# Optimization experiments

Measured on AMD Instinct MI355X. Metric: run time of the kernel, lower is better.

## Reference

```python
import math
import jax
import jax.numpy as jnp
from jax import lax
import numpy as np

D_MODEL = 1024
BATCH = 32
SEQ = 256
DEPTH = 2
DEC_BATCH = 4
DEC_SEQ = 4096
PAST_LEN = 256

GRID_W = 64
D_MIX = D_MODEL
SSM_WIDTH = D_MIX // 4
SSM_CH_PER_GROUP = 16
SSM_GROUPS = SSM_WIDTH // SSM_CH_PER_GROUP
SSM_STATE = 64
NA_WIDTH = D_MIX // 2
NA_HEAD_DIM = 64
NA_HEADS = NA_WIDTH // NA_HEAD_DIM
NA_MAX_ROWS = 8
NA_COLS = 16
GM_WIDTH = D_MIX - SSM_WIDTH - NA_WIDTH
GM_GROUPS = 4
GM_CHUNK = 128
D_FF = 2816
N_MOD = 9
IN_COLS = SSM_WIDTH + 3 * NA_WIDTH + 2 * GM_WIDTH
IN_SPLITS = (SSM_WIDTH, SSM_WIDTH + NA_WIDTH, SSM_WIDTH + 2 * NA_WIDTH, SSM_WIDTH + 3 * NA_WIDTH)
ATTN_Q_BLOCK = 128
RMS_EPS = 1e-6
LN_EPS = 1e-5
NEG_INF = -1e30


def rmsnorm(x, g):
    x32 = x.astype(jnp.float32)
    y = x32 * lax.rsqrt(jnp.mean(x32 * x32, axis=-1, keepdims=True) + RMS_EPS)
    return (y * g.astype(jnp.float32)).astype(x.dtype)


def layernorm(x):
    x32 = x.astype(jnp.float32)
    xc = x32 - jnp.mean(x32, axis=-1, keepdims=True)
    var = jnp.mean(xc * xc, axis=-1, keepdims=True)
    return (xc * lax.rsqrt(var + LN_EPS)).astype(x.dtype)


def modulate(h, shift, scale):
    return h * (1.0 + scale) + shift


def swiglu_ffn(h, w_in, w_out):
    gate, up = jnp.split(h @ w_in, 2, axis=-1)
    return (jax.nn.silu(gate) * up) @ w_out


def adaln(cond, w_ada, b_ada):
    mod = jax.nn.silu(cond) @ w_ada + b_ada
    return mod.reshape(cond.shape[0], N_MOD, D_MODEL)


def _linear_recurrence(e1, e2):
    a1, b1 = e1
    a2, b2 = e2
    return a1 * a2, a2 * b1 + b2


def ssm_mixer(x_ssm, lp, init_state):
    f32 = jnp.float32
    b_, seq_len, _ = x_ssm.shape
    u = x_ssm.astype(f32).reshape(b_, seq_len, SSM_GROUPS, SSM_CH_PER_GROUP)
    uc = u.astype(jnp.complex64)
    y = lp['ssm_d'].astype(f32).reshape(SSM_GROUPS, SSM_CH_PER_GROUP) * u
    finals = []
    for d in range(2):
        reverse = d == 1
        lam = lax.complex(lp['ssm_lambda_re'][d].astype(f32), lp['ssm_lambda_im'][d].astype(f32))
        dt = jnp.exp(lp['ssm_log_dt'][d].astype(f32))[:, None]
        lbar = jnp.exp(lam * dt)
        b_mat = lax.complex(lp['ssm_b_re'][d].astype(f32), lp['ssm_b_im'][d].astype(f32))
        bbar = ((lbar - 1.0) / lam)[..., None] * b_mat
        c_mat = lax.complex(lp['ssm_c_re'][d].astype(f32), lp['ssm_c_im'][d].astype(f32))
        bu = jnp.einsum('gpc,blgc->blgp', bbar, uc)
        if init_state is not None:
            s0 = lax.complex(init_state[:, d, ..., 0].astype(f32), init_state[:, d, ..., 1].astype(f32))
            edge = seq_len - 1 if reverse else 0
            bu = bu.at[:, edge].add(lbar * s0)
        a = jnp.broadcast_to(lbar, bu.shape)
        _, s = lax.associative_scan(_linear_recurrence, (a, bu), axis=1, reverse=reverse)
        y = y + jnp.real(jnp.einsum('gcp,blgp->blgc', c_mat, s))
        if init_state is None:
            fin = s[:, 0] if reverse else s[:, seq_len - 1]
            finals.append(jnp.stack([jnp.real(fin), jnp.imag(fin)], axis=-1))
    y = jax.nn.gelu(y.reshape(b_, seq_len, SSM_WIDTH))
    y = y * jax.nn.sigmoid(y @ lp['ssm_glu_w'].astype(f32) + lp['ssm_glu_b'].astype(f32))
    final_state = jnp.stack(finals, axis=1) if init_state is None else None
    return y.astype(x_ssm.dtype), final_state


def dense_attention(q, k, v):
    b_, s_len, h_, dh = q.shape
    nb = s_len // ATTN_Q_BLOCK
    qb = jnp.moveaxis(q.reshape(b_, nb, ATTN_Q_BLOCK, h_, dh), 1, 0)
    scale = dh ** -0.5

    def block(qi):
        s = jnp.einsum('bqhd,bkhd->bhqk', qi, k).astype(jnp.float32) * scale
        p = jax.nn.softmax(s, axis=-1).astype(v.dtype)
        return jnp.einsum('bhqk,bkhd->bqhd', p, v)

    out = lax.map(block, qb)
    return jnp.moveaxis(out, 0, 1).reshape(b_, s_len, h_ * dh)


def neighbourhood_attention(q, k, v, k_ctx, v_ctx, rpb):
    b_, seq_len, h_, dh = q.shape
    rows = seq_len // GRID_W
    kh = min(NA_MAX_ROWS, rows)
    kw = NA_COLS
    kb = 2 * kw
    nb = GRID_W // kw
    qcol = np.arange(GRID_W).reshape(nb, kw)
    kc0 = np.clip(np.arange(nb) * kw - kw // 2, 0, GRID_W - kb)
    kcol = kc0[:, None] + np.arange(kb)[None, :]
    cs = np.clip(qcol - kw // 2, 0, GRID_W - kw)
    win = (kcol[:, None, :] >= cs[:, :, None]) & (kcol[:, None, :] < cs[:, :, None] + kw)
    dc = np.clip(kcol[:, None, :] - qcol[:, :, None], -(kw - 1), kw - 1) + (kw - 1)
    bias_c = rpb[:, :, dc]
    q_g = q.reshape(b_, rows, GRID_W, h_, dh)
    k_g = k.reshape(b_, rows, GRID_W, h_, dh)
    v_g = v.reshape(b_, rows, GRID_W, h_, dh)
    scale = dh ** -0.5

    def row_block(r):
        rs = jnp.clip(r - kh // 2, 0, rows - kh)
        k_blk = lax.dynamic_slice_in_dim(k_g, rs, kh, axis=1)[:, :, kcol]
        v_blk = lax.dynamic_slice_in_dim(v_g, rs, kh, axis=1)[:, :, kcol]
        q_r = lax.dynamic_index_in_dim(q_g, r, axis=1, keepdims=False).reshape(b_, nb, kw, h_, dh)
        s_win = jnp.einsum('bnqhd,bknchd->bhnqkc', q_r, k_blk).astype(jnp.float32) * scale
        dr = rs + jnp.arange(kh) - r + (NA_MAX_ROWS - 1)
        bias = jnp.transpose(jnp.take(bias_c, dr, axis=1), (0, 2, 3, 1, 4))
        s_win = jnp.where(win[None, None, :, :, None, :], s_win + bias[None].astype(jnp.float32), NEG_INF)
        s_ctx = jnp.einsum('bnqhd,bkhd->bhnqk', q_r, k_ctx).astype(jnp.float32) * scale
        logits = jnp.concatenate([s_win.reshape(b_, h_, nb, kw, kh * kb), s_ctx], axis=-1)
        p = jax.nn.softmax(logits, axis=-1).astype(v.dtype)
        p_win = p[..., :kh * kb].reshape(b_, h_, nb, kw, kh, kb)
        p_ctx = p[..., kh * kb:]
        o = jnp.einsum('bhnqkc,bknchd->bnqhd', p_win, v_blk) + jnp.einsum('bhnqk,bkhd->bnqhd', p_ctx, v_ctx)
        return o.reshape(b_, GRID_W, h_, dh)

    out = lax.map(row_block, jnp.arange(rows))
    return jnp.moveaxis(out, 0, 1).reshape(b_, seq_len, h_ * dh)


def spatial_gating(uv, ws, bs):
    b_, seq_len, _ = uv.shape
    u, v = jnp.split(jax.nn.gelu(uv), 2, axis=-1)
    v = layernorm(v)
    vc = v.reshape(b_, seq_len // GM_CHUNK, GM_CHUNK, GM_GROUPS, GM_WIDTH // GM_GROUPS)
    sp = jnp.einsum('gij,bnjgc->bnigc', ws, vc) + jnp.transpose(bs)[:, :, None]
    return u * sp.reshape(b_, seq_len, GM_WIDTH)


def token_mixing(h, lp, ctx_kv, ssm_init):
    b_, seq_len, _ = h.shape
    x_ssm, q, k, v, uv = jnp.split(h @ lp['w_in'], IN_SPLITS, axis=-1)
    y_ssm, ssm_final = ssm_mixer(x_ssm, lp, ssm_init)
    q = rmsnorm(q.reshape(b_, seq_len, NA_HEADS, NA_HEAD_DIM), lp['na_q_norm'])
    k = rmsnorm(k.reshape(b_, seq_len, NA_HEADS, NA_HEAD_DIM), lp['na_k_norm'])
    v = v.reshape(b_, seq_len, NA_HEADS, NA_HEAD_DIM)
    if ctx_kv is None:
        y_na = dense_attention(q, k, v)
    else:
        y_na = neighbourhood_attention(q, k, v, ctx_kv[0], ctx_kv[1], lp['na_rpb'])
    y_gm = spatial_gating(uv, lp['gm_ws'], lp['gm_bs'])
    out = jnp.concatenate([y_ssm, y_na, y_gm], axis=-1) @ lp['w_out']
    ctx_state = (k, v, ssm_final) if ctx_kv is None else None
    return out, ctx_state


def trunk_layer(x, mod, lp, ctx_kv, ssm_init):
    mod = mod.astype(x.dtype)
    sh1, sc1, g1, sh2, sc2, g2, sh3, sc3, g3 = [mod[:, i][:, None, :] for i in range(N_MOD)]
    h = modulate(rmsnorm(x, lp['norm_ffn1']), sh1, sc1)
    x = x + 0.5 * g1 * swiglu_ffn(h, lp['ffn1_w_in'], lp['ffn1_w_out'])
    h = modulate(rmsnorm(x, lp['norm_mix']), sh2, sc2)
    mix, ctx_state = token_mixing(h, lp, ctx_kv, ssm_init)
    x = x + g2 * mix
    h = modulate(rmsnorm(x, lp['norm_ffn2']), sh3, sc3)
    x = x + 0.5 * g3 * swiglu_ffn(h, lp['ffn2_w_in'], lp['ffn2_w_out'])
    return x, ctx_state


def setup_inputs(seed: int = 0) -> dict:
    key = jax.random.key(seed)
    ks = jax.random.split(key, 40)
    f32 = jnp.float32

    def nrm(k, shape, scale):
        return jax.random.normal(k, shape, f32) * scale

    def gain(k, shape):
        return 1.0 + 0.01 * jax.random.normal(k, shape, f32)

    ssm_shape = (DEPTH, 2, SSM_GROUPS, SSM_STATE)
    n_idx = jnp.arange(SSM_STATE, dtype=f32)
    return {
        'x_prompt': nrm(ks[0], (BATCH, SEQ, D_MODEL), 1.0),
        'x_sample': nrm(ks[1], (DEC_BATCH, DEC_SEQ, D_MODEL), 1.0),
        'c': nrm(ks[2], (DEC_BATCH, D_MODEL), 1.0),
        'cache_k': nrm(ks[3], (DEC_BATCH, DEPTH, PAST_LEN, NA_HEADS, NA_HEAD_DIM), 1.0),
        'cache_v': nrm(ks[4], (DEC_BATCH, DEPTH, PAST_LEN, NA_HEADS, NA_HEAD_DIM), 1.0),
        'state_ssm': nrm(ks[5], (DEC_BATCH, DEPTH, 2, SSM_GROUPS, SSM_STATE, 2), 0.1),
        'c_ctx': nrm(ks[6], (D_MODEL,), 1.0),
        'w_ada': nrm(ks[7], (DEPTH, D_MODEL, N_MOD * D_MODEL), 0.02),
        'b_ada': nrm(ks[8], (DEPTH, N_MOD * D_MODEL), 0.02),
        'norm_ffn1': gain(ks[9], (DEPTH, D_MODEL)),
        'ffn1_w_in': nrm(ks[10], (DEPTH, D_MODEL, 2 * D_FF), D_MODEL ** -0.5),
        'ffn1_w_out': nrm(ks[11], (DEPTH, D_FF, D_MODEL), D_FF ** -0.5),
        'norm_mix': gain(ks[12], (DEPTH, D_MODEL)),
        'w_in': nrm(ks[13], (DEPTH, D_MODEL, IN_COLS), D_MODEL ** -0.5),
        'w_out': nrm(ks[14], (DEPTH, D_MIX, D_MODEL), D_MIX ** -0.5),
        'ssm_lambda_re': -0.5 + nrm(ks[15], ssm_shape, 0.01),
        'ssm_lambda_im': math.pi * n_idx + nrm(ks[16], ssm_shape, 0.01),
        'ssm_log_dt': jax.random.uniform(ks[17], (DEPTH, 2, SSM_GROUPS), f32, math.log(1e-3), math.log(1e-1)),
        'ssm_b_re': nrm(ks[18], (DEPTH, 2, SSM_GROUPS, SSM_STATE, SSM_CH_PER_GROUP), (2 * SSM_CH_PER_GROUP) ** -0.5),
        'ssm_b_im': nrm(ks[19], (DEPTH, 2, SSM_GROUPS, SSM_STATE, SSM_CH_PER_GROUP), (2 * SSM_CH_PER_GROUP) ** -0.5),
        'ssm_c_re': nrm(ks[20], (DEPTH, 2, SSM_GROUPS, SSM_CH_PER_GROUP, SSM_STATE), (2 * SSM_STATE) ** -0.5),
        'ssm_c_im': nrm(ks[21], (DEPTH, 2, SSM_GROUPS, SSM_CH_PER_GROUP, SSM_STATE), (2 * SSM_STATE) ** -0.5),
        'ssm_d': nrm(ks[22], (DEPTH, SSM_WIDTH), 1.0),
        'ssm_glu_w': nrm(ks[23], (DEPTH, SSM_WIDTH, SSM_WIDTH), SSM_WIDTH ** -0.5),
# ... rest of the reference not shown
```

## Files before the change

### kernel.hip

```cpp
#include <hip/hip_runtime.h>
#include <hip/hip_cooperative_groups.h>
#include <cstdio>
#include <cstdint>

typedef unsigned short bf16_t;
namespace {
constexpr int D = 1024, BATCH = 32, SEQ = 256, DEPTH = 2, DB = 4, DSEQ = 4096, PAST = 256;
constexpr int GW = 64, SSMW = 256, NAW = 512, NH = 8, HD = 64, GMW = 256, FF = 2816, NMOD = 9, INC = 2304;
constexpr int SG = 16, SC = 16, SP = 64;
constexpr int MC = BATCH * SEQ, ML = DB * DSEQ, MT = MC + ML;
constexpr size_t MiB = 1u << 20;
constexpr size_t WS_CTL = 0, WS_MOD = 1 * MiB, WS_SSMP = 2 * MiB, WS_CK = 3 * MiB, WS_CVT = 5 * MiB, WS_E = 7 * MiB;
constexpr size_t WS_WSB = 13 * MiB, WS_GLT = 13 * MiB + MiB / 2;
constexpr size_t WS_BMF = 14 * MiB, WS_CFF = 14 * MiB + MiB / 2;
constexpr size_t WS_SHW = MiB + 384 * 1024, WS_ROWSS = 15 * MiB, WS_WN = 15 * MiB + 768 * 1024;
constexpr int SHW_LAYER = 5 * (2 * 2 * FF + INC), SHW_J1 = 5 * 2 * FF, SHW_J2 = 5 * (2 * FF + INC);
constexpr size_t WS_W = 16 * MiB, WS_H = 96 * MiB, WS_ACT = 144 * MiB;
constexpr size_t WS_XSSM = 144 * MiB, WS_Q = 168 * MiB, WS_K = 192 * MiB, WS_VT = 216 * MiB, WS_U = 240 * MiB, WS_VG = 252 * MiB;
constexpr size_t WS_SIN = 264 * MiB, WS_MIX = 276 * MiB, WS_XH2B = 324 * MiB, WS_END = 332 * MiB;
constexpr size_t XH_OUT_OFF = 48 * MiB; constexpr int XH2_SPLIT_PM = 80;
constexpr size_t O_YP = 0, O_YS = (size_t)MC * D, O_CK = (size_t)MT * D, O_CV = O_CK + (size_t)BATCH * DEPTH * SEQ * NAW,
                 O_ST = O_CV + (size_t)BATCH * DEPTH * SEQ * NAW;

__device__ __forceinline__ float bf2f(bf16_t v) { return __uint_as_float(((unsigned)v) << 16); }
// ... 671 lines not shown
    sa = sa * QK_SCALE_LOG2E; sb = sb * QK_SCALE_LOG2E;
    softmax_pv_step(sa, sb, m, lsum, o, vf);
}
__device__ __forceinline__ void attn_merge(float& m, float& lsum, f32x4 (&o)[4], const float m2, const float l2, const f32x4 (&o2)[4]) {
    const float mn = fmaxf(m, m2), fa = __builtin_amdgcn_exp2f(m - mn), fb = __builtin_amdgcn_exp2f(m2 - mn);
    m = mn; lsum = lsum * fa + l2 * fb;
#pragma unroll
    for (int dt = 0; dt < 4; ++dt) o[dt] = o[dt] * fa + o2[dt] * fb;
}
__device__ __forceinline__ void attn_store(bf16_t* orow, float lsum, const f32x4 (&o)[4]) {
    lsum += __shfl_xor(lsum, 16); lsum += __shfl_xor(lsum, 32);
    const float inv = 1.f / lsum;
#pragma unroll
    for (int dt = 0; dt < 4; ++dt) { uint2 w; w.x = pg8::cvt_pk_bf16(o[dt][0] * inv, o[dt][1] * inv); w.y = pg8::cvt_pk_bf16(o[dt][2] * inv, o[dt][3] * inv); *(uint2*)(orow + 16 * dt) = w; }
}
__device__ __forceinline__ void attn_ctx_phase(LAS unsigned char* lds, int vcu, int G) {
    const int tid = tid_opaque(), lane = tid & 63, wave = __builtin_amdgcn_readfirstlane(tid >> 6), r = lane & 15, q4 = lane >> 4;
    const bf16_t* Q = (const bf16_t*)(PWS + WS_Q); const bf16_t* K = (const bf16_t*)(PWS + WS_K); const bf16_t* VT = (const bf16_t*)(PWS + WS_VT);
    bf16_t* MIX = (bf16_t*)(PWS + WS_MIX);
    for (int it = vcu; it < BATCH * NH; it += G) {
        const int h = it % NH, b = it / NH;
        static_assert(SEQ / 16 == 2 * NWAVES, "two tasks per wave");
        bf16x8 qa[2][2];
#pragma unroll
        for (int ti = 0; ti < 2; ++ti) { const size_t rq = (size_t)b * SEQ + (wave + ti * NWAVES) * 16 + r; qa[ti][0] = ldg8(Q + rq * NAW + h * HD + 8 * q4); qa[ti][1] = ldg8(Q + rq * NAW + h * HD + 32 + 8 * q4); }
        __syncthreads();
        attn_stage_kv(lds, K + (size_t)b * SEQ * NAW + h * HD, NAW, VT + (size_t)(b * NH + h) * HD * SEQ, tid);
        __syncthreads();
#pragma unroll
        for (int ti = 0; ti < 2; ++ti) {
            const int task = wave + ti * NWAVES;
            const size_t rowq = (size_t)b * SEQ + task * 16 + r;
            bf16x8 qf[2];
            qf[0] = qa[ti][0]; qf[1] = qa[ti][1];
            f32x4 o[4]; float m = -1e30f, lsum = 0.f;
#pragma unroll
            for (int dt = 0; dt < 4; ++dt) o[dt] = (f32x4){0.f, 0.f, 0.f, 0.f};
            f32x4 o2[4]; float m2 = -1e30f, l2 = 0.f;
#pragma unroll
            for (int dt = 0; dt < 4; ++dt) o2[dt] = (f32x4){0.f, 0.f, 0.f, 0.f};
#pragma unroll
            for (int i = 0; i < 4; ++i) { f32x4 sa, sb, ta, tb; bf16x8 v1[4], v2[4];
                attn_lds_logits(lds, 32 * i, qf, sa, sb, v1, r, q4); attn_lds_logits(lds, 128 + 32 * i, qf, ta, tb, v2, r, q4);
                softmax_pv_step2(sa, sb, m, lsum, o, v1, ta, tb, m2, l2, o2, v2); }
            attn_merge(m, lsum, o, m2, l2, o2);
            attn_store(MIX + rowq * D + SSMW + h * HD + 4 * q4, lsum, o);
        }
    }
    __syncthreads();
}
constexpr int NAV_STRIDE = 520, NA_WV_OFF = 512 * AK_STRIDE * 2, NA_WB_OFF = NA_WV_OFF + 64 * NAV_STRIDE * 2;
static_assert(NA_WB_OFF + 15 * 32 * 4 <= LDS_CTL_OFF && ATT_V_OFF + 64 * AV_STRIDE * 2 <= NA_WB_OFF, "NA lds map");
__device__ __forceinline__ void na_stage_window(LAS unsigned char* lds, const bf16_t* kg, const bf16_t* vg, int row0, int nrows, int tid) {
    LAS bf16_t* kl = (LAS bf16_t*)lds; LAS bf16_t* vl = (LAS bf16_t*)(lds + NA_WV_OFF);
    const int ntok = nrows * 64;
    {
        bf16x8 kr[8];
#pragma unroll
        for (int i = 0; i < 8; ++i) { const int c = tid + NWAVES * 64 * i, part = c & 7; int tok = c >> 3; tok = tok < ntok ? tok : ntok - 1; kr[i] = ldg8(kg + (size_t)(row0 * GW + tok) * NAW + part * 8); }
#pragma unroll
        for (int i = 0; i < 8; ++i) { const int c = tid + NWAVES * 64 * i, tok = c >> 3, part = c & 7; if (tok < ntok) *(LAS bf16x8*)(kl + tok * AK_STRIDE + part * 8) = kr[i]; }
    }
    {
        bf16x8 vr[8];
#pragma unroll
        for (int i = 0; i < 8; ++i) { const int c = tid + NWAVES * 64 * i, d = c >> 6; int part = c & 63; part = part * 8 < ntok ? part : (ntok >> 3) - 1; vr[i] = ldg8(vg + (size_t)d * DSEQ + row0 * GW + part * 8); }
#pragma unroll
        for (int i = 0; i < 8; ++i) { const int c = tid + NWAVES * 64 * i, d = c >> 6, part = c & 63; if (part * 8 < ntok) *(LAS bf16x8*)(vl + d * NAV_STRIDE + part * 8) = vr[i]; }
    }
}
__device__ __forceinline__ void attn_na_phase(LAS unsigned char* lds, int l, int vcu, int G) {
    const int tid = tid_opaque(), lane = tid & 63, wave = __builtin_amdgcn_readfirstlane(tid >> 6), r = lane & 15, q4 = lane >> 4;
    const bf16_t* Q = (const bf16_t*)(PWS + WS_Q); const bf16_t* K = (const bf16_t*)(PWS + WS_K); const bf16_t* VT = (const bf16_t*)(PWS + WS_VT);
    bf16_t* MIX = (bf16_t*)(PWS + WS_MIX);
    const float* rpb_l = PIN(27) + (size_t)l * NH * 15 * 31;
    const int koff = 8 * (r >> 2) + (r & 3);
    constexpr int NT = 2, IR = 2 * NT;
    const int nb = wave & 3, rl0 = wave >> 2;
    const int qcol = nb * 16 + r;
    int kc0 = nb * 16 - 8; kc0 = kc0 < 0 ? 0 : (kc0 > GW - 32 ? GW - 32 : kc0);
    int cs = qcol - 8; cs = cs < 0 ? 0 : (cs > GW - 16 ? GW - 16 : cs);
    int bidx[8];
#pragma unroll
    for (int i = 0; i < 8; ++i) { const int kcol = kc0 + 8 * q4 + i; const bool valid = kcol >= cs && kcol < cs + 16;
        int dc = kcol - qcol + 15; dc = dc < 0 ? 0 : (dc > 30 ? 30 : dc); bidx[i] = valid ? dc : 31; }
    for (int it = vcu; it < DB * NH * (GW / IR); it += G) {
        const int rg = it % (GW / IR), h = (it / (GW / IR)) % NH, b = it / ((GW / IR) * NH);
        const int R0 = rg * IR;
        int lo = R0 - 4; lo = lo < 0 ? 0 : (lo > GW - 8 ? GW - 8 : lo);
        int hi = R0 + IR - 1 - 4; hi = (hi < 0 ? 0 : (hi > GW - 8 ? GW - 8 : hi)) + 7;
        const bf16_t* kg = K + ((size_t)MC + (size_t)b * DSEQ) * NAW + h * HD;
        const bf16_t* vg = VT + (size_t)MC * NAW + (size_t)(b * NH + h) * HD * DSEQ;
        const bf16_t* qbase = Q + ((size_t)MC + (size_t)b * DSEQ + (R0 + rl0) * GW + qcol) * NAW + h * HD + 8 * q4;
        bf16x8 qa[NT][2];
#pragma unroll
        for (int t = 0; t < NT; ++t) { qa[t][0] = ldg8(qbase + (size_t)t * 2 * GW * NAW); qa[t][1] = ldg8(qbase + (size_t)t * 2 * GW * NAW + 32); }
        __syncthreads();
        attn_stage_kv(lds, (const bf16_t*)(PWS + WS_CK) + (((size_t)l * DB + b) * NH + h) * PAST * HD, HD, (const bf16_t*)(PWS + WS_CVT) + (((size_t)l * DB + b) * NH + h) * HD * PAST, tid);
        if (tid < 15 * 32) { const int dr = tid >> 5, dc = tid & 31; ((LAS float*)(lds + NA_WB_OFF))[tid] = dc < 31 ? rpb_l[(size_t)h * 15 * 31 + dr * 31 + dc] * 1.4426950408889634f : -1e30f; }
        __syncthreads();
        f32x4 o[NT][4]; float m[NT], ls[NT];
#pragma unroll
        for (int t = 0; t < NT; ++t) {
            bf16x8 qf[2]; qf[0] = qa[t][0]; qf[1] = qa[t][1];
            m[t] = -1e30f; ls[t] = 0.f;
#pragma unroll
            for (int dt = 0; dt < 4; ++dt) o[t][dt] = (f32x4){0.f, 0.f, 0.f, 0.f};
#pragma unroll 2
            for (int k0 = 0; k0 < PAST; k0 += 32) { f32x4 sa, sb; bf16x8 v1[4];
                attn_lds_logits(lds, k0, qf, sa, sb, v1, r, q4);
                softmax_pv_step(sa, sb, m[t], ls[t], o[t], v1); }
            __builtin_amdgcn_sched_barrier(0);
        }
        const LAS float* btab = (const LAS float*)(lds + NA_WB_OFF);
#pragma unroll 1
        for (int pass = 0; pass < 2; ++pass) {
            const int base = lo + 8 * pass, nrows = pass == 0 ? 8 : hi - (lo + 8) + 1;
            __syncthreads();
            na_stage_window(lds, kg, vg, base, nrows, tid);
            __syncthreads();
#pragma unroll
            for (int t = 0; t < NT; ++t) {
                const int row = R0 + rl0 + 2 * t;
                bf16x8 qf[2]; qf[0] = qa[t][0]; qf[1] = qa[t][1];
                int rs = row - 4; rs = rs < 0 ? 0 : (rs > GW - 8 ? GW - 8 : rs);
#pragma unroll 1
                for (int sl = 0; sl < nrows; ++sl) {
                    const int wr = base + sl;
                    if (wr < rs || wr >= rs + 8) continue;
                    const LAS bf16_t* ka = (const LAS bf16_t*)lds + (sl * GW + kc0 + koff) * AK_STRIDE + 8 * q4;
                    const LAS bf16_t* vl = (const LAS bf16_t*)(lds + NA_WV_OFF) + r * NAV_STRIDE + sl * GW + kc0 + 8 * q4;
                    const bf16x8 a0 = *(const LAS bf16x8*)ka, a1 = *(const LAS bf16x8*)(ka + 32), b0 = *(const LAS bf16x8*)(ka + 4 * AK_STRIDE), b1 = *(const LAS bf16x8*)(ka + 4 * AK_STRIDE + 32);
                    bf16x8 vf[4];
#pragma unroll
                    for (int dt = 0; dt < 4; ++dt) vf[dt] = *(const LAS bf16x8*)(vl + dt * 16 * NAV_STRIDE);
                    f32x4 sa, sb; qk_tiles(a0, a1, b0, b1, qf, sa, sb);
                    const LAS float* brow = btab + (wr - row + 7) * 32;
#pragma unroll
                    for (int i = 0; i < 4; ++i) { sa[i] = fmaf(sa[i], QK_SCALE_LOG2E, brow[bidx[i]]); sb[i] = fmaf(sb[i], QK_SCALE_LOG2E, brow[bidx[4 + i]]); }
                    softmax_pv_step(sa, sb, m[t], ls[t], o[t], vf);
                }
                __builtin_amdgcn_sched_barrier(0);
            }
        }
#pragma unroll
        for (int t = 0; t < NT; ++t) {
            const size_t rowq = (size_t)MC + (size_t)b * DSEQ + (R0 + rl0 + 2 * t) * GW + qcol;
            attn_store(MIX + rowq * D + SSMW + h * HD + 4 * q4, ls[t], o[t]);
        }
    }
    __syncthreads();
}
constexpr int GT_STRIDE = 136;
__device__ __forceinline__ void gate_phase(LAS unsigned char* lds, int l, int first, int stride) {
    const int tid = tid_opaque(), lane = tid & 63, wave = __builtin_amdgcn_readfirstlane(tid >> 6), r = lane & 15, q4 = lane >> 4;
    LAS bf16_t* vt = (LAS bf16_t*)lds;
    const bf16_t* VG = (const bf16_t*)(PWS + WS_VG); const bf16_t* U = (const bf16_t*)(PWS + WS_U);
    const bf16_t* wsb = (const bf16_t*)(PWS + WS_WSB) + (size_t)l * 4 * 128 * 128;
    const float* bs = PIN(29) + (size_t)l * 4 * 128;
    bf16_t* MIX = (bf16_t*)(PWS + WS_MIX);
    for (int it = first; it < MT / 128; it += stride) {
        const size_t base = (size_t)it * 128;
        const int i = wave * 16 + r;
        bf16x8 bfrag[4][4];
#pragma unroll
        for (int g = 0; g < 4; ++g)
#pragma unroll
            for (int ks = 0; ks < 4; ++ks) bfrag[g][ks] = ldg8(wsb + ((size_t)g * 128 + i) * 128 + 8 * q4 + 32 * ks);
        uint2 uu[4][4]; float bsv[4];
#pragma unroll
        for (int g = 0; g < 4; ++g) { bsv[g] = bs[g * 128 + i];
#pragma unroll
            for (int ct = 0; ct < 4; ++ct) uu[g][ct] = *(const uint2*)(U + (base + i) * GMW + g * 64 + ct * 16 + 4 * q4); }
        __syncthreads();
        {
            const int t = tid >> 2, qc = tid & 3;
            const u32x4* vr = (const u32x4*)(VG + (base + t) * GMW + 64 * qc);
            u32x4 raw[8];
#pragma unroll
            for (int j = 0; j < 8; ++j) raw[j] = vr[j];
            float x[64]; float sm = 0.f;
#pragma unroll
            for (int j = 0; j < 8; ++j)
#pragma unroll
                for (int e = 0; e < 4; ++e) { x[8 * j + 2 * e] = __uint_as_float(raw[j][e] << 16); x[8 * j + 2 * e + 1] = __uint_as_float(raw[j][e] & 0xffff0000u); sm += x[8 * j + 2 * e] + x[8 * j + 2 * e + 1]; }
            sm += __shfl_xor(sm, 1); sm += __shfl_xor(sm, 2);
            const float mean = sm * (1.f / GMW);
            float sq = 0.f;
#pragma unroll
            for (int c = 0; c < 64; ++c) { x[c] -= mean; sq += x[c] * x[c]; }
            sq += __shfl_xor(sq, 1); sq += __shfl_xor(sq, 2);
            const float rstd = rsqrtf(sq * (1.f / GMW) + 1e-5f);
#pragma unroll
            for (int c = 0; c < 64; ++c) vt[(64 * qc + c) * GT_STRIDE + t] = f2bf(x[c] * rstd);
        }
        __syncthreads();
#pragma unroll
        for (int g = 0; g < 4; ++g) {
            f32x4 acc[4];
#pragma unroll
            for (int ct = 0; ct < 4; ++ct) acc[ct] = (f32x4){0.f, 0.f, 0.f, 0.f};
#pragma unroll
            for (int ks = 0; ks < 4; ++ks)
#pragma unroll
                for (int ct = 0; ct < 4; ++ct) {
                    const bf16x8 afrag = *(const LAS bf16x8*)(vt + (g * 64 + ct * 16 + r) * GT_STRIDE + 32 * ks + 8 * q4);
                    acc[ct] = __builtin_amdgcn_mfma_f32_16x16x32_bf16(afrag, bfrag[g][ks], acc[ct], 0, 0, 0);
                }
#pragma unroll
            for (int ct = 0; ct < 4; ++ct) {
                const int ch = g * 64 + ct * 16 + 4 * q4;
                const float u0 = __uint_as_float(uu[g][ct].x << 16), u1 = __uint_as_float(uu[g][ct].x & 0xffff0000u), u2 = __uint_as_float(uu[g][ct].y << 16), u3 = __uint_as_float(uu[g][ct].y & 0xffff0000u);
                uint2 w; w.x = pg8::cvt_pk_bf16(u0 * (acc[ct][0] + bsv[g]), u1 * (acc[ct][1] + bsv[g])); w.y = pg8::cvt_pk_bf16(u2 * (acc[ct][2] + bsv[g]), u3 * (acc[ct][3] + bsv[g]));
                *(uint2*)(MIX + (base + i) * D + SSMW + NAW + ch) = w;
            }
        }
    }
    __syncthreads();
}
constexpr int CH = 64, NCHUNK = MT / CH;
constexpr int BU_STRIDE = 132, SB_STRIDE = 136, YB_STRIDE = 264;
constexpr int SSM_WAVE_BYTES = 16 * BU_STRIDE * 4 + 16 * SB_STRIDE * 2, SSM_YB_OFF = NWAVES * SSM_WAVE_BYTES;
static_assert(SSM_WAVE_BYTES % 16 == 0 && SSM_YB_OFF + CH * YB_STRIDE * 2 <= LDS_CTL_OFF, "ssm lds map");
__device__ __forceinline__ float2 cmul(float2 a, float2 b) { return make_float2(a.x * b.x - a.y * b.y, a.x * b.y + a.y * b.x); }
__device__ __forceinline__ float2 cfma(float2 a, float2 b, float2 c) { return make_float2(fmaf(a.x, b.x, fmaf(-a.y, b.y, c.x)), fmaf(a.x, b.y, fmaf(a.y, b.x, c.y))); }
__device__ __forceinline__ void ssm_load_bm(bf16x8 (&bm)[8], const bf16x8* BMFg, int lane) {
#pragma unroll
    for (int tau = 0; tau < 8; ++tau) bm[tau] = BMFg[tau * 64 + lane];
}
__device__ __forceinline__ bf16x8 ssm_cvt_u(const f32x4 a, const f32x4 b, int q4) {
    const float u[8] = {a[0], a[1], a[2], a[3], b[0], b[1], b[2], b[3]};
    u32x4 w; unsigned ww[4];
#pragma unroll
    for (int i = 0; i < 4; ++i) {
        const unsigned hp = pg8::cvt_pk_bf16(u[2 * i], u[2 * i + 1]);
        const unsigned lp = pg8::cvt_pk_bf16(u[2 * i] - __uint_as_float(hp << 16), u[2 * i + 1] - __uint_as_float(hp & 0xffff0000u));
        ww[i] = (q4 & 2) ? lp : hp;
    }
    w.x = ww[0]; w.y = ww[1]; w.z = ww[2]; w.w = ww[3];
    return __builtin_bit_cast(bf16x8, w);
}
__device__ __forceinline__ bf16x8 ssm_load_u(const float* XS, size_t trow0, int g, int r, int q4) {
    const f32x4* src = (const f32x4*)(XS + (trow0 + r) * SSMW + g * SC + 8 * (q4 & 1));
    return ssm_cvt_u(src[0], src[1], q4);
}
__device__ __forceinline__ void ssm_bu_to_lds(LAS float* bul, const bf16x8 (&bm)[8], const bf16x8 uf, int r, int q4) {
#pragma unroll
    for (int tau = 0; tau < 8; ++tau) {
        const f32x4 d = __builtin_amdgcn_mfma_f32_16x16x32_bf16(bm[tau], uf, (f32x4){0.f, 0.f, 0.f, 0.f}, 0, 0, 0);
        *(LAS f32x4*)(bul + r * BU_STRIDE + 16 * tau + 4 * q4) = d;
    }
}
template <int DIR> __device__ __forceinline__ float2 ssm_dir_a(const bf16x8 (&uf)[4], LAS float* bul, const float2* LB, int l, int g, int lane, int r, int q4) {
    constexpr int d = DIR;
    const int pbase = ((l * 2 + d) * SG + g) * SP;
    const float2 lb = LB[pbase + lane];
    bf16x8 bm[8]; ssm_load_bm(bm, (const bf16x8*)(PWS + WS_BMF) + (size_t)((l * 2 + d) * SG + g) * 8 * 64, lane);
    float2 s = make_float2(0.f, 0.f);
    const LAS float* brd = bul + 2 * lane;
#pragma unroll
    for (int si = 0; si < 4; ++si) {
        ssm_bu_to_lds(bul, bm, uf[d ? 3 - si : si], r, q4);
#pragma unroll
        for (int step = 0; step < 16; ++step) { const f32x2 bv2 = *(const LAS f32x2*)(brd + (d ? 15 - step : step) * BU_STRIDE); s = cfma(lb, s, make_float2(bv2[0], bv2[1])); }
    }
    return s;
}
__device__ __forceinline__ void ssm_pass_a(LAS unsigned char* lds, int l, int vcu, int G) {
    const int tid = tid_opaque(), lane = tid & 63, wave = __builtin_amdgcn_readfirstlane(tid >> 6), r = lane & 15, q4 = lane >> 4;
    LAS float* bul = (LAS float*)(lds + wave * SSM_WAVE_BYTES);
    const float* XS = (const float*)(PWS + WS_XSSM);
    const float2* LB = (const float2*)(PWS + WS_SSMP);
    float2* E = (float2*)(PWS + WS_E);
    for (int ci = vcu; ci < NCHUNK; ci += G) {
        bf16x8 uf[2][4];
        {
            f32x4 ur[2][4][2];
#pragma unroll
            for (int gi = 0; gi < 2; ++gi)
#pragma unroll
                for (int sub = 0; sub < 4; ++sub) { const f32x4* src = (const f32x4*)(XS + ((size_t)ci * CH + sub * 16 + r) * SSMW + (wave * 2 + gi) * SC + 8 * (q4 & 1)); ur[gi][sub][0] = src[0]; ur[gi][sub][1] = src[1]; }
#pragma unroll
            for (int gi = 0; gi < 2; ++gi)
#pragma unroll
                for (int sub = 0; sub < 4; ++sub) uf[gi][sub] = ssm_cvt_u(ur[gi][sub][0], ur[gi][sub][1], q4);
        }
        float2 se[2][2];
        se[0][0] = ssm_dir_a<0>(uf[0], bul, LB, l, wave * 2 + 0, lane, r, q4);
        se[0][1] = ssm_dir_a<1>(uf[0], bul, LB, l, wave * 2 + 0, lane, r, q4);
        se[1][0] = ssm_dir_a<0>(uf[1], bul, LB, l, wave * 2 + 1, lane, r, q4);
        se[1][1] = ssm_dir_a<1>(uf[1], bul, LB, l, wave * 2 + 1, lane, r, q4);
#pragma unroll
        for (int gi = 0; gi < 2; ++gi)
#pragma unroll
            for (int d = 0; d < 2; ++d) E[((size_t)ci * 2 + d) * SG * SP + (wave * 2 + gi) * SP + lane] = se[gi][d];
    }
}
__device__ __forceinline__ void ssm_carry(int l, int vcu, int G) {
    const int tid = tid_opaque(), lane = tid & 63, wave = __builtin_amdgcn_readfirstlane(tid >> 6);
    const float2* LB = (const float2*)(PWS + WS_SSMP);
    const float2* E = (const float2*)(PWS + WS_E); float2* SIN = (float2*)(PWS + WS_SIN);
    const float* st0 = PIN(5);
    for (int wi = wave * G + vcu; wi < (BATCH + DB) * 2 * SG; wi += G * NWAVES) {
        const bool lat = wi < DB * 2 * SG;
        const int w2 = lat ? wi : wi - DB * 2 * SG, g = w2 % SG, d = (w2 / SG) & 1, sq = w2 / (2 * SG);
        const int nC = lat ? DSEQ / CH : SEQ / CH, cbase = lat ? MC / CH + sq * (DSEQ / CH) : sq * (SEQ / CH);
        float2 lt = LB[((l * 2 + d) * SG + g) * SP + lane];
#pragma unroll
        for (int i = 0; i < 6; ++i) lt = cmul(lt, lt);
        float2 s = make_float2(0.f, 0.f);
        if (lat) { const float* st = st0 + (((((size_t)sq * DEPTH + l) * 2 + d) * SG + g) * SP + lane) * 2; s = make_float2(st[0], st[1]); }
        const size_t off = (size_t)d * SG * SP + g * SP + lane, cs = (size_t)2 * SG * SP;
        if (lat) {
#pragma unroll 1
            for (int k0 = 0; k0 < DSEQ / CH; k0 += 32) {
                float2 e[32];
#pragma unroll
                for (int k = 0; k < 32; ++k) e[k] = E[(size_t)(cbase + (d ? DSEQ / CH - 1 - (k0 + k) : k0 + k)) * cs + off];
#pragma unroll
                for (int k = 0; k < 32; ++k) { SIN[(size_t)(cbase + (d ? DSEQ / CH - 1 - (k0 + k) : k0 + k)) * cs + off] = s; s = cfma(lt, s, e[k]); }
            }
        } else {
            float2 e[SEQ / CH];
#pragma unroll
            for (int k = 0; k < SEQ / CH; ++k) e[k] = E[(size_t)(cbase + (d ? SEQ / CH - 1 - k : k)) * cs + off];
#pragma unroll
            for (int k = 0; k < SEQ / CH; ++k) { SIN[(size_t)(cbase + (d ? SEQ / CH - 1 - k : k)) * cs + off] = s; s = cfma(lt, s, e[k]); }
        }
    }
}
template <int DIR> __device__ __forceinline__ float2 ssm_dir_b(f32x4 (&yg)[4], const bf16x8 (&uf)[4], LAS float* bul, LAS bf16_t* sbw, const float2* LB, const float2* SIN,
                                                          int l, int g, int ci, int lane, int r, int q4) {
    constexpr int d = DIR;
    const int pbase = ((l * 2 + d) * SG + g) * SP;
    const float2 lb = LB[pbase + lane];
    float2 s = SIN[((size_t)ci * 2 + d) * SG * SP + g * SP + lane];
    bf16x8 bm[8]; ssm_load_bm(bm, (const bf16x8*)(PWS + WS_BMF) + (size_t)((l * 2 + d) * SG + g) * 8 * 64, lane);
    bf16x8 cf[4];
    { const bf16x8* cff = (const bf16x8*)(PWS + WS_CFF) + (size_t)((l * 2 + d) * SG + g) * 4 * 64 + lane;
#pragma unroll
      for (int ks = 0; ks < 4; ++ks) cf[ks] = cff[ks * 64]; }
    const LAS float* brd = bul + 2 * lane; LAS bf16_t* swr = sbw + 2 * lane; const LAS bf16_t* srd = sbw + r * SB_STRIDE + 8 * q4;
#pragma unroll
    for (int si = 0; si < 4; ++si) {
        constexpr int dummy = 0; (void)dummy;
        const int sub = d ? 3 - si : si;
        ssm_bu_to_lds(bul, bm, uf[sub], r, q4);
        f32x2 buv[16];
#pragma unroll
        for (int step = 0; step < 16; ++step) buv[step] = *(const LAS f32x2*)(brd + (d ? 15 - step : step) * BU_STRIDE);
#pragma unroll
        for (int step = 0; step < 16; ++step) { s = cfma(lb, s, make_float2(buv[step][0], buv[step][1]));
            *(LAS unsigned*)(swr + (d ? 15 - step : step) * SB_STRIDE) = pg8::cvt_pk_bf16(s.x, s.y); }
#pragma unroll
        for (int ks = 0; ks < 4; ++ks) {
            const bf16x8 sf = *(const LAS bf16x8*)(srd + 32 * ks);
            yg[sub] = __builtin_amdgcn_mfma_f32_16x16x32_bf16(cf[ks], sf, yg[sub], 0, 0, 0);
        }
    }
    return s;
}
__device__ __forceinline__ void ssm_group_b(f32x4 (&yg)[4], float2 (&sfin)[2], const bf16x8 (&uf)[4], const f32x4 (&us)[4], LAS float* bul, LAS bf16_t* sbw, LAS bf16_t* yb, const float2* LB, const float2* SIN,
                                            int l, int g, int ci, int lane, int r, int q4) {
#pragma unroll
    for (int s = 0; s < 4; ++s) yg[s] = (f32x4){0.f, 0.f, 0.f, 0.f};
    const f32x4 dv = *(const f32x4*)(PIN(22) + l * SSMW + g * SC + 4 * q4);
    sfin[0] = ssm_dir_b<0>(yg, uf, bul, sbw, LB, SIN, l, g, ci, lane, r, q4);
    sfin[1] = ssm_dir_b<1>(yg, uf, bul, sbw, LB, SIN, l, g, ci, lane, r, q4);
#pragma unroll
    for (int sub = 0; sub < 4; ++sub) {
        const int t = sub * 16 + r;
#pragma unroll
        for (int i = 0; i < 4; ++i) yg[sub][i] = pg8::gelu_fast(fmaf(dv[i], us[sub][i], yg[sub][i]));
        u32x2 w; w[0] = pg8::cvt_pk_bf16(yg[sub][0], yg[sub][1]); w[1] = pg8::cvt_pk_bf16(yg[sub][2], yg[sub][3]);
        *(LAS u32x2*)(yb + t * YB_STRIDE + g * SC + 4 * q4) = w;
    }
}
__device__ __forceinline__ void ssm_pass_b(LAS unsigned char* lds, int l, int vcu, int G) {
    const int tid = tid_opaque(), lane = tid & 63, wave = __builtin_amdgcn_readfirstlane(tid >> 6), r = lane & 15, q4 = lane >> 4;
    LAS float* bul = (LAS float*)(lds + wave * SSM_WAVE_BYTES);
    LAS bf16_t* sbw = (LAS bf16_t*)(lds + wave * SSM_WAVE_BYTES + 16 * BU_STRIDE * 4);
    LAS bf16_t* yb = (LAS bf16_t*)(lds + SSM_YB_OFF);
    const float* XS = (const float*)(PWS + WS_XSSM);
    const float2* LB = (const float2*)(PWS + WS_SSMP); const float2* BB = (const float2*)(PWS + WS_SSMP + 64 * 1024);
    const float2* SIN = (const float2*)(PWS + WS_SIN);
    const bf16_t* glt = (const bf16_t*)(PWS + WS_GLT) + (size_t)l * SSMW * SSMW;
    bf16_t* MIX = (bf16_t*)(PWS + WS_MIX);
    for (int ci = vcu; ci < NCHUNK; ci += G) {
        const bool lat = ci >= MC / CH;
        const int sq = lat ? (ci - MC / CH) / (DSEQ / CH) : ci / (SEQ / CH);
        const int nC = lat ? DSEQ / CH : SEQ / CH, cbase = lat ? MC / CH + sq * (DSEQ / CH) : sq * (SEQ / CH), k = ci - cbase;
        __syncthreads();
        bf16x8 uf[2][4]; f32x4 us[2][4];
        {
            f32x4 ur[2][4][2];
#pragma unroll
            for (int gi = 0; gi < 2; ++gi)
#pragma unroll
                for (int sub = 0; sub < 4; ++sub) { const f32x4* src = (const f32x4*)(XS + ((size_t)ci * CH + sub * 16 + r) * SSMW + (wave * 2 + gi) * SC + 8 * (q4 & 1)); ur[gi][sub][0] = src[0]; ur[gi][sub][1] = src[1]; }
#pragma unroll
            for (int gi = 0; gi < 2; ++gi)
#pragma unroll
                for (int sub = 0; sub < 4; ++sub) us[gi][sub] = *(const f32x4*)(XS + ((size_t)ci * CH + sub * 16 + r) * SSMW + (wave * 2 + gi) * SC + 4 * q4);
#pragma unroll
            for (int gi = 0; gi < 2; ++gi)
#pragma unroll
                for (int sub = 0; sub < 4; ++sub) uf[gi][sub] = ssm_cvt_u(ur[gi][sub][0], ur[gi][sub][1], q4);
        }
        f32x4 yg0[4], yg1[4]; float2 sf0[2], sf1[2];
        ssm_group_b(yg0, sf0, uf[0], us[0], bul, sbw, yb, LB, SIN, l, wave * 2 + 0, ci, lane, r, q4);
        ssm_group_b(yg1, sf1, uf[1], us[1], bul, sbw, yb, LB, SIN, l, wave * 2 + 1, ci, lane, r, q4);
        const float* gb = PIN(24) + l * SSMW;
        bf16x8 af[8][2];
#pragma unroll
        for (int ks = 0; ks < 8; ++ks)
#pragma unroll
            for (int a = 0; a < 2; ++a) af[ks][a] = ldg8(glt + (size_t)(wave * 32 + a * 16 + r) * SSMW + 32 * ks + 8 * q4);
        f32x4 gbv[2];
#pragma unroll
        for (int a = 0; a < 2; ++a) gbv[a] = *(const f32x4*)(gb + wave * 32 + a * 16 + 4 * q4);
        __syncthreads();
        f32x4 z[2][4];
#pragma unroll
        for (int a = 0; a < 2; ++a)
#pragma unroll
            for (int b = 0; b < 4; ++b) z[a][b] = (f32x4){0.f, 0.f, 0.f, 0.f};
#pragma unroll
        for (int ks = 0; ks < 8; ++ks) {
            bf16x8 bfv[4];
#pragma unroll
            for (int b = 0; b < 4; ++b) bfv[b] = *(const LAS bf16x8*)(yb + (b * 16 + r) * YB_STRIDE + 32 * ks + 8 * q4);
#pragma unroll
            for (int a = 0; a < 2; ++a)
#pragma unroll
                for (int b = 0; b < 4; ++b) z[a][b] = __builtin_amdgcn_mfma_f32_16x16x32_bf16(af[ks][a], bfv[b], z[a][b], 0, 0, 0);
        }
#pragma unroll
        for (int a = 0; a < 2; ++a) {
            const int n = wave * 32 + a * 16 + 4 * q4;
            const f32x4 bv = gbv[a];
#pragma unroll
            for (int b = 0; b < 4; ++b) {
                const f32x4 yv = a ? yg1[b] : yg0[b];
                float o[4];
#pragma unroll
                for (int i = 0; i < 4; ++i) o[i] = yv[i] * __builtin_amdgcn_rcpf(1.f + __builtin_amdgcn_exp2f(-1.4426950408889634f * (z[a][b][i] + bv[i])));
                uint2 w; w.x = pg8::cvt_pk_bf16(o[0], o[1]); w.y = pg8::cvt_pk_bf16(o[2], o[3]);
                *(uint2*)(MIX + ((size_t)ci * CH + b * 16 + r) * D + n) = w;
            }
        }
        if (!lat) {
#pragma unroll
            for (int gi = 0; gi < 2; ++gi)
#pragma unroll
                for (int d = 0; d < 2; ++d)
                    if (d ? k == 0 : k == nC - 1) { const float2 sv = gi ? sf1[d] : sf0[d];
                        float* o = POUT + O_ST + (((((size_t)sq * DEPTH + l) * 2 + d) * SG + wave * 2 + gi) * SP + lane) * 2; o[0] = sv.x; o[1] = sv.y; }
        }
    }
    __syncthreads();
}

#define XB_TMO      128
#define XB_XCNT(j)  (256  + 64 * (j))
#define XB_XSUB(j)  (1280 + 64 * (j))
#define XB_XGEN(j)  (2304 + 64 * (j))
#define XB_TOP      3328
#define XB_TOPGEN   3392
#define XCD_BAR_WORDS 3456
#define XB_SPIN_CAP (1u << 18)

__device__ __forceinline__ unsigned xb_ld(unsigned* p)              { return __hip_atomic_load(p, __ATOMIC_RELAXED, __HIP_MEMORY_SCOPE_AGENT); }
__device__ __forceinline__ unsigned xb_add(unsigned* p, unsigned v) { return __hip_atomic_fetch_add(p, v, __ATOMIC_RELAXED, __HIP_MEMORY_SCOPE_AGENT); }
__device__ __forceinline__ unsigned xb_xcc_id() { return (unsigned)__builtin_amdgcn_s_getreg((3 << 11) | 20) & 0xFu; }
#define XB_SPIN(cond, bar) do { unsigned _sp = 0; while (cond) { __builtin_amdgcn_s_sleep(1); \
    if ((++_sp & 255u) == 0u) { if (xb_ld(&(bar)[XB_TMO])) break; if (_sp > XB_SPIN_CAP) { atomicAdd(&(bar)[XB_TMO], 1u); break; } } } } while (0)

struct XcdBarrier {
    unsigned* bar; unsigned x;
    volatile LAS unsigned* st;
};

__device__ __forceinline__ XcdBarrier xcd_barrier_post(unsigned* bar, volatile LAS unsigned* st) {
    XcdBarrier b; b.bar = bar; b.x = xb_xcc_id(); b.st = st;
    if (threadIdx.x == 0) (void)xb_add(&bar[XB_XCNT(b.x)], 1u);
    return b;
}
__device__ __forceinline__ void xcd_barrier_complete(unsigned* bar, unsigned x, unsigned& nloc, unsigned& nx) {
    const unsigned G = gridDim.x * gridDim.y * gridDim.z;
    unsigned sum, cnt, mine, sp = 0u;
    for (;;) {
        sum = 0u; cnt = 0u; mine = 0u;
#pragma unroll
        for (unsigned j = 0; j < 16; ++j) { const unsigned c = xb_ld(&bar[XB_XCNT(j)]); sum += c; cnt += (c > 0u) ? 1u : 0u; mine = (j == x) ? c : mine; }
        if (sum == G) break;
        __builtin_amdgcn_s_sleep(1);
        if ((++sp & 255u) == 0u) { if (xb_ld(&bar[XB_TMO])) break; if (sp > XB_SPIN_CAP) { atomicAdd(&bar[XB_TMO], 1u); break; } }
    }
    nloc = mine > 0u ? mine : 1u; nx = cnt > 0u ? cnt : 1u;
}

__device__ __forceinline__ void xcd_barrier(const XcdBarrier& b) {
    asm volatile("s_waitcnt vmcnt(0)" ::: "memory");
    __syncthreads();
    if (threadIdx.x == 0) {
        unsigned* bar = b.bar;
        __builtin_amdgcn_s_waitcnt(0);
        unsigned nloc = b.st[0], nx = b.st[1];
        if (nloc == 0u) { xcd_barrier_complete(bar, b.x, nloc, nx); b.st[0] = nloc; b.st[1] = nx; }
        const unsigned old = xb_add(&bar[XB_XSUB(b.x)], 1u);
        const unsigned gen = old / nloc;
        if (old + 1u == (gen + 1u) * nloc) {
            __builtin_amdgcn_fence(__ATOMIC_RELEASE, "agent");
            asm volatile("s_waitcnt vmcnt(0)" ::: "memory");
            const unsigned og = xb_add(&bar[XB_TOP], 1u);
            const unsigned tg = og / nx;
            if (og + 1u == (tg + 1u) * nx) xb_add(&bar[XB_TOPGEN], 1u);
            else XB_SPIN(xb_ld(&bar[XB_TOPGEN]) == tg, bar);
            __builtin_amdgcn_fence(__ATOMIC_ACQUIRE, "agent");
            xb_add(&bar[XB_XGEN(b.x)], 1u);
            asm volatile("s_waitcnt vmcnt(0)" ::: "memory");
        } else {
            XB_SPIN(xb_ld(&bar[XB_XGEN(b.x)]) == gen, bar);
            __builtin_amdgcn_fence(__ATOMIC_ACQUIRE, "agent");
            asm volatile("s_waitcnt vmcnt(0)" ::: "memory");
        }
    }
    __syncthreads();
}

__device__ __forceinline__ void passa_arrive(LAS unsigned char* lds, int l) {
    asm volatile("s_waitcnt vmcnt(0)" ::: "memory");
    __syncthreads();
    if (threadIdx.x == 0) {
        unsigned* ctl = (unsigned*)(PWS + WS_CTL); volatile LAS unsigned* st = (volatile LAS unsigned*)(lds + LDS_CTL_OFF);
        const unsigned nloc = st[0], x = xb_xcc_id();
        const unsigned old = xb_add(&ctl[CW_PASSA + 64 * (16 * l + (int)x)], 1u);
        if (old + 1u == nloc) { __builtin_amdgcn_fence(__ATOMIC_RELEASE, "agent"); asm volatile("s_waitcnt vmcnt(0)" ::: "memory"); xb_add(&ctl[CW_PASSA_TOP + 64 * l], 1u); }
    }
}
__device__ __forceinline__ void passa_wait(LAS unsigned char* lds, int l) {
    if (threadIdx.x == 0) {
        unsigned* ctl = (unsigned*)(PWS + WS_CTL); volatile LAS unsigned* st = (volatile LAS unsigned*)(lds + LDS_CTL_OFF);
        const unsigned nx = st[1];
        XB_SPIN(xb_ld(&ctl[CW_PASSA_TOP + 64 * l]) < nx, ctl + CW_BAR);
        __builtin_amdgcn_fence(__ATOMIC_ACQUIRE, "agent"); asm volatile("s_waitcnt vmcnt(0)" ::: "memory");
    }
    __syncthreads();
}

#define PHASE_FN __device__ __forceinline__
PHASE_FN void ph_prologue(LAS unsigned char* lds, int vcu, int G) { prologue_phase(lds, vcu, G); }
PHASE_FN void ph_x0(int vcu, int G) { x0_phase(vcu, G); }
PHASE_FN void ph_ffn_in(LAS unsigned char* lds, int l, int second, int G, int bx) {
    unsigned char* wl = PWS + WS_W + (size_t)l * WL_STRIDE;
    pg8::Gemm g{(const bf16_t*)(PWS + WS_H), (const bf16_t*)(wl + (second ? WO_W1B : WO_W1A)), MT, 2 * FF, D};
    pg8::StaticOrder S; S.init(MT, 2 * FF, G, bx);
    pg8::EpiFfnIn E{l, second};
    pg8::gemm_phase<pg8::EpiFfnIn, pg8::StaticOrder, true, true>(lds, g, S, E);
}
PHASE_FN void ph_res(LAS unsigned char* lds, int l, int kind, int G, int bx) {
    unsigned char* wl = PWS + WS_W + (size_t)l * WL_STRIDE;
    const bool wo = kind == 1;
    pg8::Gemm g{(const bf16_t*)(PWS + (wo ? WS_MIX : WS_ACT)), (const bf16_t*)(wl + (kind == 0 ? WO_W2A : wo ? WO_WOUT : WO_W2B)), MT, D, wo ? D : FF};
    pg8::StaticOrder S; S.init(MT, D, G, bx);
    pg8::EpiRes E{l, kind};
    pg8::gemm_phase<pg8::EpiRes, pg8::StaticOrder, true, true>(lds, g, S, E);
}
PHASE_FN void ph_win(LAS unsigned char* lds, int l, int G, int bx) {
    unsigned char* wl = PWS + WS_W + (size_t)l * WL_STRIDE;
    pg8::Gemm g{(const bf16_t*)(PWS + WS_H), (const bf16_t*)(wl + WO_WIN), MT, INC, D};
    pg8::StaticOrder S; S.init(MT, INC, G, bx);
    pg8::EpiWin E{l};
    pg8::gemm_phase<pg8::EpiWin, pg8::StaticOrder, true, true>(lds, g, S, E);
}
PHASE_FN void ph_mix1(LAS unsigned char* lds, int l, int vcu, int G, int sub) {
    for (int i = 0; i <= ((sub >> 0) & 1); ++i) ssm_pass_a(lds, l, vcu, G);
    passa_arrive(lds, l);
    for (int i = 0; i <= ((sub >> 1) & 1); ++i) attn_ctx_phase(lds, vcu, G);
    for (int i = 0; i <= ((sub >> 2) & 1); ++i) attn_na_phase(lds, l, vcu, G);
    (void)sub;
    passa_wait(lds, l); ssm_carry(l, vcu, G);
}
PHASE_FN void ph_mix2(LAS unsigned char* lds, int l, int vcu, int G) {
    if (G >= 2 && NCHUNK > G && NCHUNK <= 2 * G) { const int h0 = NCHUNK - G; gate_phase(lds, l, vcu >= h0 ? vcu - h0 : MT, G - h0); }
    else gate_phase(lds, l, vcu, G);
    ssm_pass_b(lds, l, vcu, G);
}

__global__ void __launch_bounds__(NWAVES * 64, 2) mega(Params p) {
    extern __shared__ __attribute__((aligned(16))) unsigned char lds_raw[];
    LAS unsigned char* lds = (LAS unsigned char*)lds_raw;
    const int G = gridDim.x, bx = blockIdx.x;
    const int vcu = (G % 8 == 0) ? (bx % 8) * (G / 8) + bx / 8 : bx;
    {
        volatile LAS unsigned* st0 = (volatile LAS unsigned*)(lds + LDS_CTL_OFF);
        if (threadIdx.x < 16) st0[threadIdx.x] = 0u;
        __syncthreads();
        (void)xcd_barrier_post((unsigned*)(PWS + WS_CTL) + CW_BAR, st0);
    }
    for (int ph = p.ph_lo, rep = 0; ph < p.ph_hi;) {
        int Gp = G, vp = vcu, bp = bx; asm volatile("" : "+s"(Gp), "+s"(vp), "+s"(bp));
        if (ph == PH_PRO) { ph_prologue(lds, vp, Gp); }
        else if (ph == PH_X0) { ph_x0(vp, Gp); }
        else {
            const int l = (ph - 2) / PH_PER_LAYER, q = (ph - 2) % PH_PER_LAYER + 2;
            if (q == PH_F1IN) ph_ffn_in(lds, l, 0, Gp, bp);
            else if (q == PH_F2IN) ph_ffn_in(lds, l, 1, Gp, bp);
            else if (q == PH_F1OUT) ph_res(lds, l, 0, Gp, bp);
            else if (q == PH_WOUT) ph_res(lds, l, 1, Gp, bp);
            else if (q == PH_F2OUT) ph_res(lds, l, 2, Gp, bp);
            else if (q == PH_WIN) ph_win(lds, l, Gp, bp);
            else if (q == PH_MIX1) ph_mix1(lds, l, vp, Gp, p.rep_mask >> 16);
            else if (q == PH_MIX2) ph_mix2(lds, l, vp, Gp);
        }
        const int kind = ph < 2 ? ph : (ph - 2) % PH_PER_LAYER + 2;
        const bool again = rep == 0 && ((p.rep_mask >> kind) & 1);
        if (again || ph + 1 < p.ph_hi) {
            if (ph == PH_PRO) cooperative_groups::this_grid().sync();
            else { XcdBarrier bar; bar.bar = (unsigned*)(PWS + WS_CTL) + CW_BAR; bar.x = xb_xcc_id(); bar.st = (volatile LAS unsigned*)(lds + LDS_CTL_OFF); xcd_barrier(bar); }
        }
        if (again) rep = 1; else { rep = 0; ++ph; }
    }
}
}

extern "C" void kernel_launch(void* const* d_in, const int* in_sizes, int n_in, void* d_out, int out_size, void* d_ws, size_t ws_size, hipStream_t stream) {
    static int grid = 0;
    if (grid == 0) {
        if (n_in != 33 || ws_size < WS_END) { fprintf(stderr, "kernel_launch: unexpected n_in %d / ws_size %zu\n", n_in, ws_size); grid = -1; return; }
        int dev = 0, cus = 0;
        if (hipGetDevice(&dev) != hipSuccess || hipDeviceGetAttribute(&cus, hipDeviceAttributeMultiprocessorCount, dev) != hipSuccess) { grid = -1; return; }
        if (hipFuncSetAttribute((const void*)mega, hipFuncAttributeMaxDynamicSharedMemorySize, LDS_BYTES) != hipSuccess) { fprintf(stderr, "hipFuncSetAttribute failed\n"); grid = -1; return; }
        grid = cus;
    }
    if (grid < 0) return;
    Params p{};
    for (int i = 0; i < 33; ++i) p.in[i] = (const float*)d_in[i];
    p.out = (float*)d_out; p.ws = (unsigned char*)d_ws;
    p.ph_lo = 0; p.ph_hi = NPHASES; p.rep_mask = PROBE_REP_MASK;
    if (hipMemsetAsync((char*)d_ws + WS_CTL, 0, WS_MOD + (size_t)DEPTH * 5 * NMOD * D * 4, stream) != hipSuccess) { fprintf(stderr, "memset of control words failed\n"); return; }
    void* args[] = {&p};
    const hipError_t e = hipLaunchCooperativeKernel((const void*)mega, dim3(grid), dim3(NWAVES * 64), args, LDS_BYTES, stream);
    if (e != hipSuccess) fprintf(stderr, "cooperative launch failed: %s (grid %d)\n", hipGetErrorString(e), grid);
}
```

Before: 2.601 ms.

## Split SSM pass-A per group and balance gate work across idle blocks

SSM pass A now iterates over (chunk, group-half) items, giving twice as many smaller work units to spread across the grid. The spatial-gating phase gains a split mode: when the leftover row-tiles divide evenly, each gate block handles one full tile plus half the channel groups of another, evening out load against the blocks that run ssm_pass_b. The cost is some redundant LayerNorm work on the half tiles and more loop iterations with lower per-item register reuse.

```diff
diff --git a/kernel.hip b/kernel.hip
--- a/kernel.hip
+++ b/kernel.hip
@@ -847,24 +847,24 @@
     __syncthreads();
 }
 constexpr int GT_STRIDE = 136;
-__device__ __forceinline__ void gate_phase(LAS unsigned char* lds, int l, int first, int stride) {
-    const int tid = tid_opaque(), lane = tid & 63, wave = __builtin_amdgcn_readfirstlane(tid >> 6), r = lane & 15, q4 = lane >> 4;
+template <int GLO, int GHI>
+__device__ __forceinline__ void gate_item(LAS unsigned char* lds, int l, int it, int tid, int wave, int r, int q4) {
     LAS bf16_t* vt = (LAS bf16_t*)lds;
     const bf16_t* VG = (const bf16_t*)(PWS + WS_VG); const bf16_t* U = (const bf16_t*)(PWS + WS_U);
     const bf16_t* wsb = (const bf16_t*)(PWS + WS_WSB) + (size_t)l * 4 * 128 * 128;
     const float* bs = PIN(29) + (size_t)l * 4 * 128;
     bf16_t* MIX = (bf16_t*)(PWS + WS_MIX);
-    for (int it = first; it < MT / 128; it += stride) {
+    {
         const size_t base = (size_t)it * 128;
         const int i = wave * 16 + r;
         bf16x8 bfrag[4][4];
 #pragma unroll
-        for (int g = 0; g < 4; ++g)
+        for (int g = GLO; g < GHI; ++g)
 #pragma unroll
             for (int ks = 0; ks < 4; ++ks) bfrag[g][ks] = ldg8(wsb + ((size_t)g * 128 + i) * 128 + 8 * q4 + 32 * ks);
         uint2 uu[4][4]; float bsv[4];
 #pragma unroll
-        for (int g = 0; g < 4; ++g) { bsv[g] = bs[g * 128 + i];
+        for (int g = GLO; g < GHI; ++g) { bsv[g] = bs[g * 128 + i];
 #pragma unroll
             for (int ct = 0; ct < 4; ++ct) uu[g][ct] = *(const uint2*)(U + (base + i) * GMW + g * 64 + ct * 16 + 4 * q4); }
         __syncthreads();
@@ -886,12 +886,14 @@
             for (int c = 0; c < 64; ++c) { x[c] -= mean; sq += x[c] * x[c]; }
             sq += __shfl_xor(sq, 1); sq += __shfl_xor(sq, 2);
             const float rstd = rsqrtf(sq * (1.f / GMW) + 1e-5f);
-#pragma unroll
-            for (int c = 0; c < 64; ++c) vt[(64 * qc + c) * GT_STRIDE + t] = f2bf(x[c] * rstd);
+            if (qc >= GLO && qc < GHI) {
+#pragma unroll
+                for (int c = 0; c < 64; ++c) vt[(64 * qc + c) * GT_STRIDE + t] = f2bf(x[c] * rstd);
+            }
         }
         __syncthreads();
 #pragma unroll
-        for (int g = 0; g < 4; ++g) {
+        for (int g = GLO; g < GHI; ++g) {
             f32x4 acc[4];
 #pragma unroll
             for (int ct = 0; ct < 4; ++ct) acc[ct] = (f32x4){0.f, 0.f, 0.f, 0.f};
@@ -911,6 +913,16 @@
             }
         }
     }
+}
+__device__ __forceinline__ void gate_phase(LAS unsigned char* lds, int l, int first, int stride) {
+    const int tid = tid_opaque(), lane = tid & 63, wave = __builtin_amdgcn_readfirstlane(tid >> 6), r = lane & 15, q4 = lane >> 4;
+    for (int it = first; it < MT / 128; it += stride) gate_item<0, 4>(lds, l, it, tid, wave, r, q4);
+    __syncthreads();
+}
+__device__ __forceinline__ void gate_phase_split(LAS unsigned char* lds, int l, int rb, int nb) {
+    const int tid = tid_opaque(), lane = tid & 63, wave = __builtin_amdgcn_readfirstlane(tid >> 6), r = lane & 15, q4 = lane >> 4;
+    gate_item<0, 4>(lds, l, rb, tid, wave, r, q4);
+    if (rb & 1) gate_item<2, 4>(lds, l, nb + (rb >> 1), tid, wave, r, q4); else gate_item<0, 2>(lds, l, nb + (rb >> 1), tid, wave, r, q4);
     __syncthreads();
 }
 constexpr int CH = 64, NCHUNK = MT / CH;
@@ -967,28 +979,21 @@
     const float* XS = (const float*)(PWS + WS_XSSM);
     const float2* LB = (const float2*)(PWS + WS_SSMP);
     float2* E = (float2*)(PWS + WS_E);
-    for (int ci = vcu; ci < NCHUNK; ci += G) {
-        bf16x8 uf[2][4];
+    for (int it = vcu; it < 2 * NCHUNK; it += G) {
+        const int ci = it >> 1, g = wave * 2 + (it & 1);
+        bf16x8 uf[4];
         {
-            f32x4 ur[2][4][2];
-#pragma unroll
-            for (int gi = 0; gi < 2; ++gi)
-#pragma unroll
-                for (int sub = 0; sub < 4; ++sub) { const f32x4* src = (const f32x4*)(XS + ((size_t)ci * CH + sub * 16 + r) * SSMW + (wave * 2 + gi) * SC + 8 * (q4 & 1)); ur[gi][sub][0] = src[0]; ur[gi][sub][1] = src[1]; }
-#pragma unroll
-            for (int gi = 0; gi < 2; ++gi)
-#pragma unroll
-                for (int sub = 0; sub < 4; ++sub) uf[gi][sub] = ssm_cvt_u(ur[gi][sub][0], ur[gi][sub][1], q4);
-        }
-        float2 se[2][2];
-        se[0][0] = ssm_dir_a<0>(uf[0], bul, LB, l, wave * 2 + 0, lane, r, q4);
-        se[0][1] = ssm_dir_a<1>(uf[0], bul, LB, l, wave * 2 + 0, lane, r, q4);
-        se[1][0] = ssm_dir_a<0>(uf[1], bul, LB, l, wave * 2 + 1, lane, r, q4);
-        se[1][1] = ssm_dir_a<1>(uf[1], bul, LB, l, wave * 2 + 1, lane, r, q4);
-#pragma unroll
-        for (int gi = 0; gi < 2; ++gi)
-#pragma unroll
-            for (int d = 0; d < 2; ++d) E[((size_t)ci * 2 + d) * SG * SP + (wave * 2 + gi) * SP + lane] = se[gi][d];
+            f32x4 ur[4][2];
+#pragma unroll
+            for (int sub = 0; sub < 4; ++sub) { const f32x4* src = (const f32x4*)(XS + ((size_t)ci * CH + sub * 16 + r) * SSMW + g * SC + 8 * (q4 & 1)); ur[sub][0] = src[0]; ur[sub][1] = src[1]; }
+#pragma unroll
+            for (int sub = 0; sub < 4; ++sub) uf[sub] = ssm_cvt_u(ur[sub][0], ur[sub][1], q4);
+        }
+        float2 se[2];
+        se[0] = ssm_dir_a<0>(uf, bul, LB, l, g, lane, r, q4);
+        se[1] = ssm_dir_a<1>(uf, bul, LB, l, g, lane, r, q4);
+#pragma unroll
+        for (int d = 0; d < 2; ++d) E[((size_t)ci * 2 + d) * SG * SP + g * SP + lane] = se[d];
     }
 }
 __device__ __forceinline__ void ssm_carry(int l, int vcu, int G) {
@@ -1278,7 +1283,11 @@
     passa_wait(lds, l); ssm_carry(l, vcu, G);
 }
 PHASE_FN void ph_mix2(LAS unsigned char* lds, int l, int vcu, int G) {
-    if (G >= 2 && NCHUNK > G && NCHUNK <= 2 * G) { const int h0 = NCHUNK - G; gate_phase(lds, l, vcu >= h0 ? vcu - h0 : MT, G - h0); }
+    if (G >= 2 && NCHUNK > G && NCHUNK <= 2 * G) {
+        const int h0 = NCHUNK - G, nb = G - h0;
+        if (2 * (MT / 128 - nb) == nb) { if (vcu >= h0) gate_phase_split(lds, l, vcu - h0, nb); }
+        else gate_phase(lds, l, vcu >= h0 ? vcu - h0 : MT, nb);
+    }
     else gate_phase(lds, l, vcu, G);
     ssm_pass_b(lds, l, vcu, G);
 }
```

After: 2.569 ms. About the same (-1.2%).
